# Kernel tuning notes

Measured on AMD Instinct MI355X. Metric: run time of the kernel, lower is better.

Reference implementation:

```python
import jax
import jax.numpy as jnp
from jax import lax

D_MODEL = 1024
BATCH = 8
SEQ = 4096
DEPTH = 4

GRID_W = 64
CTX_LEN = 256
N_HEADS = 4
D_INNER = 2 * D_MODEL
HEAD_V = D_INNER // N_HEADS
MLSTM_QK = D_MODEL
MLSTM_HEAD_QK = MLSTM_QK // N_HEADS
CONV_K = 3
GLA_KEY = D_MODEL // 2
GLA_HEAD_K = GLA_KEY // N_HEADS
GLA_RANK = 16
GLA_TAU = 16.0
RET_KEY = D_MODEL
RET_HEAD_K = RET_KEY // N_HEADS
ROPE_BASE = 10000.0
CHUNK = 64
NORM_EPS = 1e-6
NEG_INF = -1e30
MIXERS = ('mlstm', 'gla', 'retention')
MLSTM_IN = 2 * MLSTM_QK + 2 * D_INNER + 4 * N_HEADS
GLA_IN = 2 * GLA_KEY + 2 * D_INNER + 2 * GLA_RANK
RET_IN = 2 * RET_KEY + 2 * D_INNER


def rmsnorm(x, w):
    xf = x.astype(jnp.float32)
    y = xf * lax.rsqrt(jnp.mean(xf * xf, axis=-1, keepdims=True) + NORM_EPS)
    return (y * w.astype(jnp.float32)).astype(x.dtype)


def head_norm(y, w, center):
    if center:
        y = y - jnp.mean(y, axis=-1, keepdims=True)
    y = y * lax.rsqrt(jnp.mean(y * y, axis=-1, keepdims=True) + NORM_EPS)
    return y.reshape(y.shape[:2] + (-1,)) * w.astype(jnp.float32)


def flip_parts(t, n_ctx):
    return jnp.concatenate([jnp.flip(t[:, :n_ctx], axis=1), jnp.flip(t[:, n_ctx:], axis=1)], axis=1)


def to_chunks(t):
    b, l = t.shape[:2]
    return jnp.moveaxis(t.reshape((b, l // CHUNK, CHUNK) + t.shape[2:]), 1, 0)


def from_chunks(t):
    t = jnp.moveaxis(t, 0, 1)
    return t.reshape((t.shape[0], -1) + t.shape[3:])


def mlstm_scan(q, k, v, log_i, log_f):
    b_, _, h_, dk = q.shape
    dv = v.shape[-1]
    tri = jnp.tril(jnp.ones((CHUNK, CHUNK), dtype=bool))

    def step(carry, inp):
        c_st, n_st, m_st = carry
        qc, kc, vc, ic, fc = inp
        ic = ic.transpose(0, 2, 1)
        b = jnp.cumsum(fc.transpose(0, 2, 1), axis=-1)
        d = jnp.where(tri, b[..., :, None] - b[..., None, :] + ic[..., None, :], NEG_INF)
        inter = b + m_st[..., None]
        m_row = jnp.maximum(inter, jnp.max(d, axis=-1))
        s = jnp.einsum('bjhd,blhd->bhjl', qc, kc) * jnp.exp(d - m_row[..., None])
        w_inter = jnp.exp(inter - m_row)
        numer = (jnp.einsum('bhjl,blhv->bjhv', s, vc)
                 + jnp.einsum('bjhd,bhdv->bjhv', qc, c_st) * w_inter.transpose(0, 2, 1)[..., None])
        denom = jnp.sum(s, axis=-1) + jnp.einsum('bjhd,bhd->bhj', qc, n_st) * w_inter
        floor = jnp.maximum(jnp.abs(denom), jnp.exp(-m_row))
        h = numer / floor.transpose(0, 2, 1)[..., None]
        b_end = b[..., -1]
        g = b_end[..., None] - b + ic
        m_new = jnp.maximum(b_end + m_st, jnp.max(g, axis=-1))
        decay = jnp.exp(b_end + m_st - m_new)
        wk = kc * jnp.exp(g - m_new[..., None]).transpose(0, 2, 1)[..., None]
        c_new = decay[..., None, None] * c_st + jnp.einsum('blhd,blhv->bhdv', wk, vc)
        n_new = decay[..., None] * n_st + jnp.sum(wk, axis=1)
        return (c_new, n_new, m_new), h

    init = (jnp.zeros((b_, h_, dk, dv), jnp.float32),
            jnp.zeros((b_, h_, dk), jnp.float32),
            jnp.zeros((b_, h_), jnp.float32))
    _, hs = lax.scan(step, init, (to_chunks(q), to_chunks(k), to_chunks(v), to_chunks(log_i), to_chunks(log_f)))
    return from_chunks(hs)


def decay_scan(q, k, v, log_a):
    b_, _, h_, dk = q.shape
    dv = v.shape[-1]
    per_channel = log_a.shape[-1] > 1
    tri = jnp.tril(jnp.ones((CHUNK, CHUNK), dtype=bool))

    def step(s_st, inp):
        qc, kc, vc, ac = inp
        b = jnp.cumsum(ac, axis=1)
        if per_channel:
            rel = jnp.where(tri[None, :, :, None, None], b[:, :, None] - b[:, None], NEG_INF)
            s = jnp.einsum('bjhd,blhd,bjlhd->bhjl', qc, kc, jnp.exp(rel))
        else:
            rel = jnp.where(tri[None, :, :, None], b[:, :, None, :, 0] - b[:, None, :, :, 0], NEG_INF)
            s = jnp.einsum('bjhd,blhd->bhjl', qc, kc) * jnp.exp(rel).transpose(0, 3, 1, 2)
        o = jnp.einsum('bhjl,blhv->bjhv', s, vc) + jnp.einsum('bjhd,bhdv->bjhv', qc * jnp.exp(b), s_st)
        b_end = b[:, -1:]
        s_new = (jnp.exp(b_end[:, 0])[..., None] * s_st
                 + jnp.einsum('blhd,blhv->bhdv', kc * jnp.exp(b_end - b), vc))
        return s_new, o

    init = jnp.zeros((b_, h_, dk, dv), jnp.float32)
    _, os_ = lax.scan(step, init, (to_chunks(q), to_chunks(k), to_chunks(v), to_chunks(log_a)))
    return from_chunks(os_)


def bidirectional(scan_fn, n_ctx, shared, fw, bw):
    out_fw = scan_fn(*shared, *fw)
    out_bw = scan_fn(*[flip_parts(t, n_ctx) for t in shared], *[flip_parts(t, n_ctx) for t in bw])
    return out_fw + flip_parts(out_bw, n_ctx)


def axial_rope(t):
    s, dh = t.shape[1], t.shape[-1]
    quarter = dh // 4
    pos = jnp.arange(s, dtype=jnp.int32)
    row = (pos // GRID_W).astype(jnp.float32)
    col = (pos % GRID_W).astype(jnp.float32)
    inv_freq = ROPE_BASE ** (-jnp.arange(quarter, dtype=jnp.float32) / quarter)

    def rot(u, p):
        ang = p[:, None] * inv_freq[None, :]
        cos = jnp.cos(ang)[None, :, None, :]
        sin = jnp.sin(ang)[None, :, None, :]
        u1, u2 = u[..., :quarter], u[..., quarter:]
        return jnp.concatenate([u1 * cos - u2 * sin, u1 * sin + u2 * cos], axis=-1)

    return jnp.concatenate([rot(t[..., :dh // 2], row), rot(t[..., dh // 2:], col)], axis=-1)


def grid_conv(u_ctx, u_lat, conv_w, conv_b):
    b, s, ch = u_lat.shape
    n_ctx = u_ctx.shape[1]
    rows = s // GRID_W
    lat = lax.conv_general_dilated(u_lat.reshape(b, rows, GRID_W, ch), conv_w[:, :, None, :],
                                   window_strides=(1, 1), padding='SAME',
                                   dimension_numbers=('NHWC', 'HWIO', 'NHWC'),
                                   feature_group_count=ch).reshape(b, s, ch)
    w1 = conv_w[CONV_K // 2]
    pad = jnp.pad(u_ctx, ((0, 0), (CONV_K // 2, CONV_K // 2), (0, 0)))
    ctx_out = sum(pad[:, i:i + n_ctx] * w1[i] for i in range(CONV_K))
    return jnp.concatenate([ctx_out, lat], axis=1) + conv_b


def mlstm_mixer(u, n_ctx, in_w, conv_w, conv_b, gate_b, head_norm_w):
    b, l, _ = u.shape
    p = u @ in_w
    qk, v, z, gates = jnp.split(p, [2 * MLSTM_QK, 2 * MLSTM_QK + D_INNER, 2 * MLSTM_QK + 2 * D_INNER], axis=-1)
    qk = jax.nn.silu(grid_conv(qk[:, :n_ctx], qk[:, n_ctx:], conv_w, conv_b))
    q, k = jnp.split(qk, 2, axis=-1)
    q = q.reshape(b, l, N_HEADS, MLSTM_HEAD_QK).astype(jnp.float32)
    k = k.reshape(b, l, N_HEADS, MLSTM_HEAD_QK).astype(jnp.float32) * (MLSTM_HEAD_QK ** -0.5)
    v = v.reshape(b, l, N_HEADS, HEAD_V).astype(jnp.float32)
    g = gates.astype(jnp.float32) + gate_b.astype(jnp.float32)
    i_fw, f_fw, i_bw, f_bw = jnp.split(g, 4, axis=-1)
    h = bidirectional(mlstm_scan, n_ctx, (q, k, v),
                      (i_fw, jax.nn.log_sigmoid(f_fw)), (i_bw, jax.nn.log_sigmoid(f_bw)))
    h = head_norm(h, head_norm_w, center=True)
    return (h * jax.nn.silu(z.astype(jnp.float32))).astype(u.dtype)


def gla_mixer(u, n_ctx, in_w, gk_w2, gk_b, head_norm_w):
    b, l, _ = u.shape
    p = u @ in_w
    q, k, v, z, lr = jnp.split(p, [GLA_KEY, 2 * GLA_KEY, 2 * GLA_KEY + D_INNER, 2 * GLA_KEY + 2 * D_INNER], axis=-1)
    q = q.reshape(b, l, N_HEADS, GLA_HEAD_K).astype(jnp.float32) * (GLA_HEAD_K ** -0.5)
    k = k.reshape(b, l, N_HEADS, GLA_HEAD_K).astype(jnp.float32)
    v = v.reshape(b, l, N_HEADS, HEAD_V).astype(jnp.float32)
    lr_fw, lr_bw = jnp.split(lr, 2, axis=-1)

    def log_alpha(code, w2, bias):
        pre = jnp.einsum('blr,rk->blk', code, w2).astype(jnp.float32) + bias.astype(jnp.float32)
        return (jax.nn.log_sigmoid(pre) / GLA_TAU).reshape(b, l, N_HEADS, GLA_HEAD_K)

    o = bidirectional(decay_scan, n_ctx, (q, k, v),
                      (log_alpha(lr_fw, gk_w2[0], gk_b[0]),), (log_alpha(lr_bw, gk_w2[1], gk_b[1]),))
    o = head_norm(o, head_norm_w, center=False)
    return (o * jax.nn.silu(z.astype(jnp.float32))).astype(u.dtype)


def retention_mixer(u, n_ctx, in_w, decay_logit, head_norm_w):
    b, l, _ = u.shape
    p = u @ in_w
    q, k, v, z = jnp.split(p, [RET_KEY, 2 * RET_KEY, 2 * RET_KEY + D_INNER], axis=-1)
    q = q.reshape(b, l, N_HEADS, RET_HEAD_K).astype(jnp.float32)
    k = k.reshape(b, l, N_HEADS, RET_HEAD_K).astype(jnp.float32)
    q = jnp.concatenate([q[:, :n_ctx], axial_rope(q[:, n_ctx:])], axis=1)
    k = jnp.concatenate([k[:, :n_ctx], axial_rope(k[:, n_ctx:])], axis=1) * (RET_HEAD_K ** -0.5)
    v = v.reshape(b, l, N_HEADS, HEAD_V).astype(jnp.float32)
    log_gamma = jax.nn.log_sigmoid(decay_logit.astype(jnp.float32))
    la_fw = jnp.broadcast_to(log_gamma[0][None, None, :, None], (b, l, N_HEADS, 1))
    la_bw = jnp.broadcast_to(log_gamma[1][None, None, :, None], (b, l, N_HEADS, 1))
    o = bidirectional(decay_scan, n_ctx, (q, k, v), (la_fw,), (la_bw,))
    o = head_norm(o, head_norm_w, center=True)
    return (o * jax.nn.silu(z.astype(jnp.float32))).astype(u.dtype)


def hybrid_layer(kind, ctx_h, lat_h, c, c_ctx, norm_w, ada_w, ada_b, out_w, mixer_params, last):
    n_ctx = ctx_h.shape[1]
    ada_lat = jax.nn.silu(c) @ ada_w + ada_b
    ada_ctx = jax.nn.silu(c_ctx) @ ada_w + ada_b
    sh_l, sc_l, g_l = jnp.split(ada_lat[:, None, :], 3, axis=-1)
    sh_c, sc_c, g_c = jnp.split(ada_ctx, 3, axis=-1)
    u = jnp.concatenate([rmsnorm(ctx_h, norm_w) * (1 + sc_c) + sh_c,
                         rmsnorm(lat_h, norm_w) * (1 + sc_l) + sh_l], axis=1)
    if kind == 'mlstm':
        y = mlstm_mixer(u, n_ctx, *mixer_params)
    elif kind == 'gla':
        y = gla_mixer(u, n_ctx, *mixer_params)
    else:
        y = retention_mixer(u, n_ctx, *mixer_params)
    lat_h = lat_h + g_l * (y[:, n_ctx:] @ out_w)
    if not last:
        ctx_h = ctx_h + g_c * (y[:, :n_ctx] @ out_w)
    return ctx_h, lat_h


def setup_inputs(seed: int = 0) -> dict:
    key = jax.random.key(seed)
    keys = iter(jax.random.split(key, 64))

    def rnd(shape, std):
        return std * jax.random.normal(next(keys), shape, jnp.float32)

    inputs = {
        'x': rnd((BATCH, SEQ, D_MODEL), 1.0),
        'c': rnd((BATCH, D_MODEL), 1.0),
        'ctx': rnd((BATCH, CTX_LEN, D_MODEL), 1.0),
        'c_ctx': rnd((D_MODEL,), 1.0),
    }
    for i in range(DEPTH):
        kind = MIXERS[i % len(MIXERS)]
# ... rest of the reference not shown
```

## Files before the change

kernel.hip:

```cpp
#include <hip/hip_runtime.h>
#include <hip/hip_cooperative_groups.h>
#include <cstdio>
namespace cg = cooperative_groups;

#define LAS __attribute__((address_space(3)))
#define DI __device__ __forceinline__
typedef unsigned short bf16_t;
typedef short bf16x8 __attribute__((ext_vector_type(8)));
typedef short s16x4 __attribute__((ext_vector_type(4)));
typedef float f32x4 __attribute__((ext_vector_type(4)));
typedef float f32x2 __attribute__((ext_vector_type(2)));
typedef unsigned u32x4 __attribute__((ext_vector_type(4)));
typedef unsigned u32x2 __attribute__((ext_vector_type(2)));
typedef __bf16 bfv2 __attribute__((ext_vector_type(2)));
typedef LAS unsigned char* lds_t;

constexpr int MTOK = 34816, LTOK = 4352, NCHK = 68;
constexpr size_t SZ_BIG = (size_t)MTOK * 2048 * 2;
constexpr size_t OFF_R0 = 0;
constexpr size_t OFF_RO = SZ_BIG;
constexpr size_t OFF_RQ = 2 * SZ_BIG;
constexpr size_t OFF_RK = OFF_RQ + SZ_BIG / 2;
constexpr size_t OFF_RS = OFF_RK + SZ_BIG / 2;
constexpr size_t SZ_S = (size_t)2 * 8 * 4 * 68 * 4096 * 2;
constexpr size_t OFF_HCTX = OFF_RS + SZ_S;
constexpr size_t OFF_WT = OFF_HCTX + (size_t)8 * 256 * 1024 * 4;
constexpr size_t OFF_WO = OFF_WT + (size_t)6144 * 1024 * 2;
constexpr size_t OFF_GATES = OFF_WO + (size_t)1024 * 2048 * 2;
constexpr size_t SZ_SCAL = (size_t)2 * 8 * 4 * LTOK * 4;
constexpr size_t OFF_SA = OFF_GATES + (size_t)MTOK * 32 * 4;
constexpr size_t OFF_SC = OFF_SA + SZ_SCAL;
constexpr size_t OFF_SR = OFF_SC + SZ_SCAL;
constexpr size_t OFF_SF = OFF_SR + SZ_SCAL;
constexpr size_t OFF_SK = OFF_SF + SZ_SCAL;
constexpr size_t OFF_RSUM = OFF_SK + SZ_SCAL;
constexpr size_t OFF_DECS = OFF_RSUM + SZ_SCAL;
constexpr size_t OFF_DEC = OFF_DECS + 32768;
constexpr size_t OFF_ADA = OFF_DEC + (size_t)2 * 8 * 4 * 68 * 128 * 4;
constexpr size_t OFF_OCB = OFF_ADA + (size_t)4 * 9 * 3072 * 4;
constexpr size_t OFF_TAB = OFF_OCB + (size_t)8 * 256 * 2048 * 2;
constexpr size_t OFF_BAR = OFF_TAB + 4096;
constexpr size_t OFF_STATS = OFF_BAR + 16384;
constexpr size_t WS_END = OFF_STATS + (size_t)MTOK * 4 * 8;
constexpr int LDS_BYTES = 147456;

#ifndef REP_GEMM
#define REP_GEMM 1
#endif
#ifndef REP_SCAN
#define REP_SCAN 1
#endif
#ifndef REP_P3
#define REP_P3 1
#endif
#ifndef REP_SYNC
#define REP_SYNC 0
#endif
#ifndef REP_P1
#define REP_P1 1
#endif
struct Params { const float* in[38]; float* out; unsigned char* ws; };

DI int otid() { int t = threadIdx.x; asm volatile("" : "+v"(t)); return t; }
DI int obid() { int t = blockIdx.x; asm volatile("" : "+s"(t)); return t; }
struct PP { float* out; unsigned char* ws; };
DI PP launder(const Params& p) { PP q; q.out = p.out; q.ws = p.ws; asm volatile("" : "+s"(q.out), "+s"(q.ws)); return q; }
DI PP launder(const PP& p) { PP q = p; asm volatile("" : "+s"(q.out), "+s"(q.ws)); return q; }
DI const float* tin(const PP& p, int i) { return ((const float* const*)(p.ws + OFF_TAB))[i]; }
DI float bf2f(unsigned b) { return __uint_as_float(b << 16); }
DI unsigned pack2(float a, float b) { f32x2 f = {a, b}; bfv2 r = __builtin_convertvector(f, bfv2); return __builtin_bit_cast(unsigned, r); }
DI bf16_t f2bf(float a) { return (bf16_t)(pack2(a, 0.f) & 0xffffu); }
DI float lo_f(unsigned w) { return __uint_as_float(w << 16); }
DI float hi_f(unsigned w) { return __uint_as_float(w & 0xffff0000u); }
DI float siluf(float v) { return v / (1.f + __expf(-v)); }
DI float logsig(float x) { return fminf(x, 0.f) - __logf(1.f + __expf(-fabsf(x))); }
DI int lbase(int l) { return l == 0 ? 4 : (l == 1 ? 13 : (l == 2 ? 21 : 28)); }
DI int lkind(int l) { return l == 1 ? 1 : (l == 2 ? 2 : 0); }
DI float shx(float v, int mask, int lane) { return __int_as_float(__builtin_amdgcn_ds_bpermute((lane ^ mask) << 2, __float_as_int(v))); }
DI float shup(float v, int o, int lane) { return __int_as_float(__builtin_amdgcn_ds_bpermute((lane - o) << 2, __float_as_int(v))); }
DI float wsum(float v, int lane) {
#pragma unroll
    for (int o = 32; o >= 1; o >>= 1) v += shx(v, o, lane);
    return v; }
DI float* hrow(const PP& p, int row) {
    const int b = row / LTOK, t = row - b * LTOK;
    return t < 256 ? (float*)(p.ws + OFF_HCTX) + (size_t)(b * 256 + t) * 1024 : p.out + (size_t)(b * 4096 + t - 256) * 1024;
}

#define XB_TMO      128
#define XB_XCNT(j)  (256  + 64 * (j))
#define XB_XSUB(j)  (1280 + 64 * (j))
#define XB_XGEN(j)  (2304 + 64 * (j))
#define XB_TOP      3328
#define XB_TOPGEN   3392
#define XCD_BAR_WORDS 3456
#define XB_SPIN_CAP (1u << 22)
DI unsigned xb_ld(unsigned* p)              { return __hip_atomic_load(p, __ATOMIC_RELAXED, __HIP_MEMORY_SCOPE_AGENT); }
DI unsigned xb_add(unsigned* p, unsigned v) { return __hip_atomic_fetch_add(p, v, __ATOMIC_RELAXED, __HIP_MEMORY_SCOPE_AGENT); }
DI unsigned xb_xcc_id() { return (unsigned)__builtin_amdgcn_s_getreg((3 << 11) | 20) & 0xFu; }
#define XB_SPIN(cond, bar) do { unsigned _sp = 0; while (cond) { __builtin_amdgcn_s_sleep(1); \
    if ((++_sp & 255u) == 0u) { if (xb_ld(&(bar)[XB_TMO])) break; if (_sp > XB_SPIN_CAP) { atomicAdd(&(bar)[XB_TMO], 1u); break; } } } } while (0)
struct XcdBarrier { unsigned* bar; unsigned x; volatile LAS unsigned* st; };
DI XcdBarrier xcd_barrier_post(unsigned* bar, volatile LAS unsigned* st) {
    XcdBarrier b; b.bar = bar; b.x = xb_xcc_id(); b.st = st;
    if (threadIdx.x == 0) (void)xb_add(&bar[XB_XCNT(b.x)], 1u);
    return b;
}
DI void xcd_barrier_complete(unsigned* bar, unsigned x, unsigned& nloc, unsigned& nx) {
    const unsigned G = gridDim.x * gridDim.y * gridDim.z;
// ... 175 lines not shown
    DI void operator()(const f32x4 (&acc)[2][2][4][2], const Unit& u, int wr, int wc, int fr, int fq) const {
        const int b = u.pm / 17, tt = u.pm % 17;
        float* base; const float* g;
        if (tt == 0) { if (last) return; base = hctx + (size_t)b * 256 * 1024; g = ada_l + 8 * 3072 + 2048; }
        else { base = out + ((size_t)b * 4096 + (size_t)(tt - 1) * 256) * 1024; g = ada_l + b * 3072 + 2048; }
        const int col0 = u.pn * BM + wc * 32 + 4 * fq;
        f32x4 gv[2][2];
#pragma unroll
        for (int bj = 0; bj < 2; ++bj)
#pragma unroll
            for (int n = 0; n < 2; ++n) gv[bj][n] = *(const f32x4*)(g + col0 + bj * HALF + n * 16);
#pragma unroll
        for (int ai = 0; ai < 2; ++ai)
#pragma unroll
            for (int m = 0; m < 4; ++m) { float* rowp = base + (size_t)(wr * 64 + fr + ai * HALF + m * 16) * 1024 + col0;
#pragma unroll
                for (int bj = 0; bj < 2; ++bj)
#pragma unroll
                    for (int n = 0; n < 2; ++n) { f32x4* q = (f32x4*)(rowp + bj * HALF + n * 16); *q = *q + gv[bj][n] * acc[ai][bj][m][n]; } }
    }
};
struct EpiGate {
    static constexpr bool PERM = true;
    bf16_t* O; const bf16_t* OCB; const f32x2* stats; const float* hw;
    DI void operator()(const f32x4 (&acc)[2][2][4][2], const Unit& u, int wr, int wc, int fr, int fq) const {
        const int row0 = u.pm * BM + wr * 64 + fr, col0 = u.pn * BM + wc * 32 + 8 * fq;
        const int b = u.pm / 17, tt = u.pm % 17;
#pragma unroll
        for (int ai = 0; ai < 2; ++ai)
#pragma unroll
            for (int m = 0; m < 4; ++m) { const int row = row0 + ai * HALF + m * 16;
#pragma unroll
                for (int bj = 0; bj < 2; ++bj) { const int col = col0 + bj * HALF;
                    bf16_t* op = O + (size_t)row * 2048 + col;
                    const u32x4 ov = *(const u32x4*)op;
                    float o[8] = {lo_f(ov.x), hi_f(ov.x), lo_f(ov.y), hi_f(ov.y), lo_f(ov.z), hi_f(ov.z), lo_f(ov.w), hi_f(ov.w)};
                    if (tt == 0) { const u32x4 cv = *(const u32x4*)(OCB + (size_t)(b * 256 + (row - u.pm * BM)) * 2048 + col);
                        o[0] += lo_f(cv.x); o[1] += hi_f(cv.x); o[2] += lo_f(cv.y); o[3] += hi_f(cv.y); o[4] += lo_f(cv.z); o[5] += hi_f(cv.z); o[6] += lo_f(cv.w); o[7] += hi_f(cv.w); }
                    const f32x2 st = stats[(size_t)row * 4 + (col >> 9)];
                    const f32x4 w0 = *(const f32x4*)(hw + col), w1 = *(const f32x4*)(hw + col + 4);
                    const f32x4 z0 = acc[ai][bj][m][0], z1 = acc[ai][bj][m][1];
                    float y[8];
#pragma unroll
                    for (int e = 0; e < 4; ++e) { y[e] = (o[e] - st.x) * st.y * w0[e] * siluf(z0[e]); y[4 + e] = (o[4 + e] - st.x) * st.y * w1[e] * siluf(z1[e]); }
                    u32x4 w; w.x = pack2(y[0], y[1]); w.y = pack2(y[2], y[3]); w.z = pack2(y[4], y[5]); w.w = pack2(y[6], y[7]);
                    *(u32x4*)op = w; } }
    }
};
}

DI void phase0(const Params& p, lds_t lds) {
    const int tid = otid(), bid = obid(), G = gridDim.x;
    { const f32x4* x4 = (const f32x4*)p.in[0]; f32x4* o4 = (f32x4*)p.out; const size_t n = (size_t)8 * 4096 * 1024 / 4;
      for (size_t i = (size_t)bid * 512 + tid; i < n; i += (size_t)G * 512) o4[i] = x4[i];
      const f32x4* c4 = (const f32x4*)p.in[2]; f32x4* h4 = (f32x4*)(p.ws + OFF_HCTX); const size_t m = (size_t)8 * 256 * 1024 / 4;
      for (size_t i = (size_t)bid * 512 + tid; i < m; i += (size_t)G * 512) h4[i] = c4[i]; }
    if (tid == 0) {
#pragma unroll
        for (int i = 0; i < 38; ++i) ((const float**)(p.ws + OFF_TAB))[i] = p.in[i]; }
    LAS float* sc = (LAS float*)lds;
    LAS float* red = sc + 9 * 1024;
    float* ada = (float*)(p.ws + OFF_ADA);
    bool loaded = false;
    for (int it = bid; it < 192; it += G) {
        if (!loaded) { for (int i = tid; i < 9 * 1024; i += 512) { const float v = i < 8192 ? p.in[1][i] : p.in[3][i - 8192]; sc[i] = siluf(v); } __syncthreads(); loaded = true; }
        const int l = it / 48, cb = it % 48, cl = tid & 63, kp = tid >> 6, col = cb * 64 + cl;
        const float* aw = l == 0 ? p.in[5] : (l == 1 ? p.in[14] : (l == 2 ? p.in[22] : p.in[29])); const float* ab = l == 0 ? p.in[6] : (l == 1 ? p.in[15] : (l == 2 ? p.in[23] : p.in[30]));
        float acc[9];
#pragma unroll
        for (int i = 0; i < 9; ++i) acc[i] = 0.f;
        for (int k = kp * 128; k < kp * 128 + 128; ++k) { const float w = aw[(size_t)k * 3072 + col];
#pragma unroll
            for (int i = 0; i < 9; ++i) acc[i] += sc[i * 1024 + k] * w; }
#pragma unroll
        for (int i = 0; i < 9; ++i) red[(kp * 9 + i) * 64 + cl] = acc[i];
        __syncthreads();
        for (int o = tid; o < 9 * 64; o += 512) { const int i = o >> 6, c = o & 63; float s = 0.f; for (int q = 0; q < 8; ++q) s += red[(q * 9 + i) * 64 + c];
            ada[(size_t)(l * 9 + i) * 3072 + cb * 64 + c] = s + ab[cb * 64 + c]; }
        __syncthreads();
    }
}

DI void transpose_tile(const float* src, int ldsrc, int r0, int c0, bf16_t* dst, int lddst, lds_t lds) {
    LAS float* t = (LAS float*)lds;
    const int tid = otid(), rr = tid >> 3, cs = (tid & 7) * 8;
    const f32x4 a = *(const f32x4*)(src + (size_t)(r0 + rr) * ldsrc + c0 + cs), b = *(const f32x4*)(src + (size_t)(r0 + rr) * ldsrc + c0 + cs + 4);
#pragma unroll
    for (int e = 0; e < 4; ++e) { t[rr * 65 + cs + e] = a[e]; t[rr * 65 + cs + 4 + e] = b[e]; }
    __syncthreads();
    const int c = tid >> 3, rs = (tid & 7) * 8;
    u32x4 w; w.x = pack2(t[(rs + 0) * 65 + c], t[(rs + 1) * 65 + c]); w.y = pack2(t[(rs + 2) * 65 + c], t[(rs + 3) * 65 + c]);
    w.z = pack2(t[(rs + 4) * 65 + c], t[(rs + 5) * 65 + c]); w.w = pack2(t[(rs + 6) * 65 + c], t[(rs + 7) * 65 + c]);
    *(u32x4*)(dst + (size_t)(c0 + c) * lddst + r0 + rs) = w;
    __syncthreads();
}

template <int NG, int STATS>
DI void p1_rows(const PP& pin, lds_t lds, int l, bf16_t* U, const float* inw, int ldin, int goff, const float* gate_b) {
    const PP p = launder(pin);
    const int tid = otid(), wid = tid >> 6, lane = tid & 63;
    LAS float* wT = (LAS float*)lds;
    if (NG > 0) {
        for (int idx = tid; idx < 1024 * NG; idx += 512) { const int k = idx / NG, n = idx % NG; wT[n * 1024 + k] = inw[(size_t)k * ldin + goff + n]; }
        __syncthreads();
    }
    const float* nw = tin(p, lbase(l)); const float* ada = (const float*)(p.ws + OFF_ADA) + (size_t)l * 9 * 3072;
    float* gates = (float*)(p.ws + OFF_GATES);
    f32x4 nw4[4];
#pragma unroll
    for (int i = 0; i < 4; ++i) nw4[i] = *(const f32x4*)(nw + lane * 4 + 256 * i);
    for (int row = blockIdx.x * 8 + wid; row < MTOK; row += gridDim.x * 8) {
        const float* hp = hrow(p, row);
        const int b = row / LTOK, t = row - b * LTOK; const float* ad = ada + (t < 256 ? 8 : b) * 3072;
        f32x4 x[4]; float ss = 0.f;
#pragma unroll
        for (int i = 0; i < 4; ++i) { x[i] = *(const f32x4*)(hp + lane * 4 + 256 * i); ss += x[i][0] * x[i][0] + x[i][1] * x[i][1] + x[i][2] * x[i][2] + x[i][3] * x[i][3]; }
        ss = wsum(ss, lane); const float rstd = rsqrtf(ss * (1.f / 1024.f) + 1e-6f);
#pragma unroll
        for (int i = 0; i < 4; ++i) { const f32x4 sh = *(const f32x4*)(ad + lane * 4 + 256 * i), scl = *(const f32x4*)(ad + 1024 + lane * 4 + 256 * i);
            x[i] = x[i] * rstd * nw4[i] * (scl + 1.f) + sh;
            u32x2 w; w.x = pack2(x[i][0], x[i][1]); w.y = pack2(x[i][2], x[i][3]);
            *(u32x2*)(U + (size_t)row * 1024 + lane * 4 + 256 * i) = w; }
        if (STATS) {
            const bf16_t* Og = (const bf16_t*)(p.ws + OFF_RO); const bf16_t* OCB = (const bf16_t*)(p.ws + OFF_OCB); f32x2* stg = (f32x2*)(p.ws + OFF_STATS);
            f32x2 mine = {0.f, 1.f};
#pragma unroll
            for (int hh = 0; hh < 4; ++hh) {
                const int col = hh * 512 + lane * 8;
                const u32x4 ov = *(const u32x4*)(Og + (size_t)row * 2048 + col);
                float o[8] = {lo_f(ov.x), hi_f(ov.x), lo_f(ov.y), hi_f(ov.y), lo_f(ov.z), hi_f(ov.z), lo_f(ov.w), hi_f(ov.w)};
                if (t < 256) { const u32x4 cv = *(const u32x4*)(OCB + (size_t)(b * 256 + t) * 2048 + col);
                    o[0] += lo_f(cv.x); o[1] += hi_f(cv.x); o[2] += lo_f(cv.y); o[3] += hi_f(cv.y); o[4] += lo_f(cv.z); o[5] += hi_f(cv.z); o[6] += lo_f(cv.w); o[7] += hi_f(cv.w); }
                float mean = 0.f;
                if (STATS == 1) { float sm = 0.f;
#pragma unroll
                    for (int e = 0; e < 8; ++e) sm += o[e];
                    mean = wsum(sm, lane) * (1.f / 512.f); }
                float qq = 0.f;
#pragma unroll
                for (int e = 0; e < 8; ++e) { const float dlt = o[e] - mean; qq += dlt * dlt; }
                const float rstd = rsqrtf(wsum(qq, lane) * (1.f / 512.f) + 1e-6f);
                if (lane == hh) mine = (f32x2){mean, rstd};
            }
            if (lane < 4) stg[(size_t)row * 4 + lane] = mine;
        }
        if (NG > 0) {
            float myg = 0.f;
#pragma unroll 4
            for (int n = 0; n < NG; ++n) { float s = 0.f;
#pragma unroll
                for (int i = 0; i < 4; ++i) { const f32x4 w = *(const LAS f32x4*)(wT + n * 1024 + lane * 4 + 256 * i); s += x[i][0] * w[0] + x[i][1] * w[1] + x[i][2] * w[2] + x[i][3] * w[3]; }
                s = wsum(s, lane); if (lane == n) myg = s; }
            if (lane < NG) gates[(size_t)row * 32 + lane] = myg + (gate_b ? gate_b[lane] : 0.f);
        }
    }
}

DI void phase_p1(const Params& pin, lds_t lds, int l, bool full) {
    const PP p = launder(pin);
    const int kind = lkind(l), lb = lbase(l);
    const float* inw = tin(p, lb + 3);
    const int ldin = kind == 0 ? 6160 : (kind == 1 ? 5152 : 6144), nmain = kind == 1 ? 5120 : 6144;
    if (full) {
        bf16_t* WT = (bf16_t*)(p.ws + OFF_WT); bf16_t* WO = (bf16_t*)(p.ws + OFF_WO);
        const float* ow = tin(p, lb + (kind == 0 ? 8 : (kind == 1 ? 7 : 6)));
        const int nt_in = 16 * (nmain / 64), nt_all = nt_in + 32 * 16;
        for (int it = blockIdx.x; it < nt_all; it += gridDim.x) {
            if (it < nt_in) { const int rt = it % 16, ct = it / 16; transpose_tile(inw, ldin, rt * 64, ct * 64, WT, 1024, lds); }
            else { const int j = it - nt_in, rt = j % 32, ct = j / 32; transpose_tile(ow, 1024, rt * 64, ct * 64, WO, 2048, lds); }
        }
        bf16_t* U = (bf16_t*)(p.ws + OFF_RQ);
        if (kind == 0) p1_rows<16, 0>(p, lds, l, U, inw, ldin, 6144, tin(p, lb + 6));
        else if (kind == 1) p1_rows<32, 0>(p, lds, l, U, inw, ldin, 5120, nullptr);
        else p1_rows<0, 0>(p, lds, l, U, inw, ldin, 0, nullptr);
    } else {
        p1_rows<0, 0>(p, lds, l, (bf16_t*)(p.ws + OFF_RQ), inw, ldin, 0, nullptr);
    }
}

DI int chunk_of(int dir, int s) { return dir == 0 ? s : (s < 4 ? 3 - s : 71 - s); }

DI void mlstm_chain(const Params& pin, lds_t lds, int b, int h) {
    const PP p = launder(pin);
    const int tid = otid(), wid = tid >> 6, lane = tid & 63;
    LAS float* btok = (LAS float*)lds;
    LAS float* ctok = btok + 2 * LTOK;
    LAS float* ptok = ctok + 2 * LTOK;
    LAS float* Bc = ptok + 2 * LTOK;
    LAS float* PMc = Bc + 136;
    LAS float* Mst = PMc + 136;
    const float* gates = (const float*)(p.ws + OFF_GATES);
    for (int q = wid; q < 136; q += 8) {
        const int dir = q / 68, c = q % 68;
        const int tk = c * 64 + (dir ? 63 - lane : lane);
        const float* gr = gates + (size_t)(b * LTOK + tk) * 32 + dir * 8 + h;
        const float gi = gr[0], lf = logsig(gr[4]);
        float bc = lf;
#pragma unroll
        for (int o = 1; o < 64; o <<= 1) { const float t = shup(bc, o, lane); if (lane >= o) bc += t; }
        const float cc = gi - bc; float pm = cc;
#pragma unroll
        for (int o = 1; o < 64; o <<= 1) { const float t = shup(pm, o, lane); if (lane >= o) pm = fmaxf(pm, t); }
        btok[dir * LTOK + tk] = bc; ctok[dir * LTOK + tk] = cc; ptok[dir * LTOK + tk] = pm;
        if (lane == 63) { Bc[q] = bc; PMc[q] = pm; }
    }
    __syncthreads();
    if (tid < 2) { float m = 0.f; for (int s = 0; s < 68; ++s) { const int c = chunk_of(tid, s); Mst[tid * 68 + c] = m; m = Bc[tid * 68 + c] + fmaxf(m, PMc[tid * 68 + c]); } }
// ... 308 lines not shown
            dst += h * 512 + vs * 128 + 16 * wid + 4 * fq;
            if (s >= 36) { const u32x2 o = oo[rb]; v[0] += lo_f(o.x); v[1] += hi_f(o.x); v[2] += lo_f(o.y); v[3] += hi_f(o.y); }
            u32x2 w; w.x = pack2(v[0], v[1]); w.y = pack2(v[2], v[3]); *(u32x2*)dst = w; }
        bf16x8 bvs[2];
#pragma unroll
        for (int ks = 0; ks < 2; ++ks) {
            if (kind != 1) { const f32x4 c0 = *(const LAS f32x4*)(rl + 32 * ks + 8 * fq), c1 = *(const LAS f32x4*)(rl + 32 * ks + 8 * fq + 4);
                const u32x4 v = __builtin_bit_cast(u32x4, bv[ks]); u32x4 w;
                w.x = pack2(lo_f(v.x) * c0[0], hi_f(v.x) * c0[1]); w.y = pack2(lo_f(v.y) * c0[2], hi_f(v.y) * c0[3]);
                w.z = pack2(lo_f(v.z) * c1[0], hi_f(v.z) * c1[1]); w.w = pack2(lo_f(v.w) * c1[2], hi_f(v.w) * c1[3]);
                bvs[ks] = __builtin_bit_cast(bf16x8, w); }
            else bvs[ks] = bv[ks];
        }
#pragma unroll
        for (int t = 0; t < NT; ++t) {
            f32x4 d4 = {dsc, dsc, dsc, dsc};
            if (kind == 1) d4 = *(const LAS f32x4*)(decl + 16 * t + 4 * fq);
            f32x4 stv = S.st[t] * d4;
#pragma unroll
            for (int ks = 0; ks < 2; ++ks) { const bf16x8 ka = *(const LAS bf16x8*)(KTl + (16 * t + fr) * 144 + ks * 64 + fq * 16); stv = MFMA16(ka, bvs[ks], stv); }
            S.st[t] = stv;
        }
        __syncthreads();
    }
}

template <int DK>
DI void phase_scan(const Params& p, lds_t lds, int kind) {
    const int G = gridDim.x, nround = (256 + G - 1) / G;
    for (int rd = 0; rd < nround; ++rd) {
        const int item = rd * G + blockIdx.x; const bool valid = item < 256;
        ScanState<DK> S;
#pragma unroll
        for (int t = 0; t < DK / 16; ++t) S.st[t] = (f32x4){0.f, 0.f, 0.f, 0.f};
        S.nreg = 0.f;
        if (valid) {
            LAS float* nl = (LAS float*)(lds + 64 * (DK * 2 + 16) + DK * 144 + 128 * 144 + 64 * 144) + 384;
            nl[otid()] = 0.f;
            __syncthreads();
            scan_steps<DK>(p, lds, kind, item, 0, 36, S);
        }
        xcd_barrier(p, lds);
        if (valid) scan_steps<DK>(p, lds, kind, item, 36, 68, S);
    }
}

DI void phase_p5(const Params& pin, int l) {
    const PP p = launder(pin);
    const int kind = lkind(l), lb = lbase(l);
    const int tid = otid(), wid = tid >> 6, lane = tid & 63;
    const float* hw = tin(p, lb + (kind == 0 ? 7 : (kind == 1 ? 6 : 5)));
    bf16_t* Og = (bf16_t*)(p.ws + OFF_RO); const bf16_t* Z = (const bf16_t*)(p.ws + OFF_R0); const bf16_t* OCB = (const bf16_t*)(p.ws + OFF_OCB);
    const bool center = kind != 1;
    for (int row = blockIdx.x * 8 + wid; row < MTOK; row += gridDim.x * 8) {
        const int b = row / LTOK, t = row - b * LTOK;
#pragma unroll
        for (int h = 0; h < 4; ++h) {
            const int col = h * 512 + lane * 8;
            const u32x4 ov = *(const u32x4*)(Og + (size_t)row * 2048 + col);
            float o[8] = {lo_f(ov.x), hi_f(ov.x), lo_f(ov.y), hi_f(ov.y), lo_f(ov.z), hi_f(ov.z), lo_f(ov.w), hi_f(ov.w)};
            if (t < 256) { const u32x4 cv = *(const u32x4*)(OCB + (size_t)(b * 256 + t) * 2048 + col);
                o[0] += lo_f(cv.x); o[1] += hi_f(cv.x); o[2] += lo_f(cv.y); o[3] += hi_f(cv.y); o[4] += lo_f(cv.z); o[5] += hi_f(cv.z); o[6] += lo_f(cv.w); o[7] += hi_f(cv.w); }
            float mean = 0.f;
            if (center) { float s = 0.f;
#pragma unroll
                for (int e = 0; e < 8; ++e) s += o[e];
                mean = wsum(s, lane) * (1.f / 512.f); }
            float q = 0.f;
#pragma unroll
            for (int e = 0; e < 8; ++e) { o[e] -= mean; q += o[e] * o[e]; }
            const float rstd = rsqrtf(wsum(q, lane) * (1.f / 512.f) + 1e-6f);
            const u32x4 zv = *(const u32x4*)(Z + (size_t)row * 2048 + col);
            const float z[8] = {lo_f(zv.x), hi_f(zv.x), lo_f(zv.y), hi_f(zv.y), lo_f(zv.z), hi_f(zv.z), lo_f(zv.w), hi_f(zv.w)};
            const f32x4 w0 = *(const f32x4*)(hw + col), w1 = *(const f32x4*)(hw + col + 4);
            float y[8];
#pragma unroll
            for (int e = 0; e < 8; ++e) y[e] = o[e] * rstd * (e < 4 ? w0[e] : w1[e - 4]) * siluf(z[e]);
            u32x4 w; w.x = pack2(y[0], y[1]); w.y = pack2(y[2], y[3]); w.z = pack2(y[4], y[5]); w.w = pack2(y[6], y[7]);
            *(u32x4*)(Og + (size_t)row * 2048 + col) = w;
        }
    }
}

DI void phase_final(const Params& pin) {
    const PP p = launder(pin);
    const int tid = otid(), wid = tid >> 6, lane = tid & 63;
    const float* nw = tin(p, 37);
    for (int row = blockIdx.x * 8 + wid; row < 8 * 4096; row += gridDim.x * 8) {
        float* hp = p.out + (size_t)row * 1024;
        f32x4 x[4]; float ss = 0.f;
#pragma unroll
        for (int i = 0; i < 4; ++i) { x[i] = *(const f32x4*)(hp + lane * 4 + 256 * i); ss += x[i][0] * x[i][0] + x[i][1] * x[i][1] + x[i][2] * x[i][2] + x[i][3] * x[i][3]; }
        ss = wsum(ss, lane); const float rstd = rsqrtf(ss * (1.f / 1024.f) + 1e-6f);
#pragma unroll
        for (int i = 0; i < 4; ++i) { const f32x4 w = *(const f32x4*)(nw + lane * 4 + 256 * i); *(f32x4*)(hp + lane * 4 + 256 * i) = x[i] * rstd * w; }
    }
}

__global__ void __launch_bounds__(512, 2) fwd_megakernel(Params p) {
    extern __shared__ __attribute__((aligned(16))) unsigned char shm[];
    lds_t lds = (lds_t)shm;
    cg::grid_group grid = cg::this_grid();
    const int G = gridDim.x, bid = blockIdx.x;
    volatile LAS unsigned* xst = (volatile LAS unsigned*)(lds + LDS_BYTES - 16);
    if (threadIdx.x == 0) { xst[0] = 0u; xst[1] = 0u; }
    __syncthreads();
    (void)xcd_barrier_post((unsigned*)(p.ws + OFF_BAR), xst);
    phase0(p, lds);
    grid.sync();
    for (int l = 0; l < 4; ++l) {
        const int kind = lkind(l);
        const int nqk = kind == 1 ? 1024 : 2048;
        phase_p1(p, lds, l, true);
        xcd_barrier(p, lds);
        {
            if (kind == 0) { for (int it = bid; it < 32; it += G) mlstm_chain(p, lds, it >> 2, it & 3); }
            const PP q = launder(p); const bf16_t* WT = (const bf16_t*)(q.ws + OFF_WT);
            pg8::Gemm g{(const bf16_t*)(q.ws + OFF_RQ), WT, MTOK, nqk, 1024};
            pg8::StaticOrder S; S.init(g.M, g.N, G, bid);
            pg8::EpiBf16 E{(bf16_t*)(q.ws + OFF_RO), nqk};
            for (int rep = 0; rep < REP_GEMM; ++rep) pg8::gemm_phase(lds, g, S, E);
        }
        {
            const PP q = launder(p); const bf16_t* WT = (const bf16_t*)(q.ws + OFF_WT);
            pg8::Gemm g{WT + (size_t)nqk * 1024, (const bf16_t*)(q.ws + OFF_RQ), 2048, MTOK, 1024};
            pg8::StaticOrder S; S.init(g.M, g.N, G, (bid + G - (kind == 1 ? 128 : 64) % G) % G);
            pg8::EpiBf16 E{(bf16_t*)(q.ws + OFF_R0), MTOK};
            for (int rep = 0; rep < REP_GEMM; ++rep) pg8::gemm_phase(lds, g, S, E);
        }
        xcd_barrier(p, lds);
        for (int rep = 0; rep < REP_P3; ++rep) { if (kind == 0) phase_p3<256, 0>(p, lds, l); else if (kind == 1) phase_p3<128, 1>(p, lds, l); else phase_p3<256, 2>(p, lds, l); }
        xcd_barrier(p, lds);
        for (int rep = 0; rep < REP_SCAN; ++rep) { if (rep) xcd_barrier(p, lds); if (kind == 1) phase_scan<128>(p, lds, kind); else phase_scan<256>(p, lds, kind); }
        xcd_barrier(p, lds);
        for (int rep = 0; rep < REP_P1; ++rep) phase_p1(p, lds, l, false);
        xcd_barrier(p, lds);
        {
            const PP q = launder(p); const bf16_t* WT = (const bf16_t*)(q.ws + OFF_WT);
            pg8::Gemm g{(const bf16_t*)(q.ws + OFF_RQ), WT + (size_t)(nqk + 2048) * 1024, MTOK, 2048, 1024};
            pg8::StaticOrder S; S.init(g.M, g.N, G, bid);
            pg8::EpiBf16 E{(bf16_t*)(q.ws + OFF_R0), 2048};
            pg8::gemm_phase(lds, g, S, E);
        }
        xcd_barrier(p, lds);
        phase_p5(p, l);
        xcd_barrier(p, lds);
        {
            const PP q = launder(p);
            pg8::Gemm g{(const bf16_t*)(q.ws + OFF_RO), (const bf16_t*)(q.ws + OFF_WO), MTOK, 1024, 2048};
            pg8::StaticOrder S; S.init(g.M, g.N, G, bid);
            pg8::EpiRes E{q.out, (float*)(q.ws + OFF_HCTX), (const float*)(q.ws + OFF_ADA) + (size_t)l * 9 * 3072, l == 3 ? 1 : 0};
            pg8::gemm_phase(lds, g, S, E);
        }
        xcd_barrier(p, lds);
    }
    for (int rep = 0; rep < REP_SYNC; ++rep) xcd_barrier(p, lds);
    phase_final(p);
}

extern "C" void kernel_launch(void* const* d_in, const int* in_sizes, int n_in, void* d_out, int out_size, void* d_ws, size_t ws_size, hipStream_t stream) {
    static int grid = 0;
    if (grid == 0) {
        if (n_in != 38 || ws_size < WS_END) { fprintf(stderr, "kernel_launch: unexpected n_in %d or ws_size %zu (< %zu)\n", n_in, ws_size, (size_t)WS_END); grid = -1; return; }
        int dev = 0, cus = 0, per_cu = 0;
        hipGetDevice(&dev);
        hipDeviceGetAttribute(&cus, hipDeviceAttributeMultiprocessorCount, dev);
// ... 17 lines not shown
```

Before: 6.594 ms.

## Pair rows per wavefront and butterfly-reduce gate dots in row-wise phases

In the row-wise phases (input norm/gates, output head-norm gating, final RMSNorm), each wavefront now issues the loads for two rows before computing either. The aim is more memory requests in flight. The gate projection replaces one full wave reduction per gate with a butterfly transpose-reduce over all NG partial sums. The weight transpose into LDS now uses vector loads, and the initial input copy issues four independent loads per iteration. The stats-computation block inside p1_rows is removed, which risks breaking consumers of OFF_STATS if STATS=1 was in use. The extra in-flight registers may also reduce occupancy.

After: 6.391 ms. 3.1% less time.

```diff
diff --git a/kernel.hip b/kernel.hip
--- a/kernel.hip
+++ b/kernel.hip
@@ -55,6 +55,9 @@
 #endif
 #ifndef REP_SYNC
 #define REP_SYNC 0
+#endif
+#ifndef REP_P1F
+#define REP_P1F 1
 #endif
 #ifndef REP_P1
 #define REP_P1 1
@@ -336,7 +339,10 @@
 DI void phase0(const Params& p, lds_t lds) {
     const int tid = otid(), bid = obid(), G = gridDim.x;
     { const f32x4* x4 = (const f32x4*)p.in[0]; f32x4* o4 = (f32x4*)p.out; const size_t n = (size_t)8 * 4096 * 1024 / 4;
-      for (size_t i = (size_t)bid * 512 + tid; i < n; i += (size_t)G * 512) o4[i] = x4[i];
+      const size_t st_ = (size_t)G * 512;
+      for (size_t i = (size_t)bid * 512 + tid; i < n; i += 4 * st_) {
+          const size_t i1 = i + st_ < n ? i + st_ : i, i2 = i + 2 * st_ < n ? i + 2 * st_ : i, i3 = i + 3 * st_ < n ? i + 3 * st_ : i;
+          const f32x4 a0 = x4[i], a1 = x4[i1], a2 = x4[i2], a3 = x4[i3]; o4[i] = a0; o4[i1] = a1; o4[i2] = a2; o4[i3] = a3; }
       const f32x4* c4 = (const f32x4*)p.in[2]; f32x4* h4 = (f32x4*)(p.ws + OFF_HCTX); const size_t m = (size_t)8 * 256 * 1024 / 4;
       for (size_t i = (size_t)bid * 512 + tid; i < m; i += (size_t)G * 512) h4[i] = c4[i]; }
     if (tid == 0) {
@@ -385,7 +391,9 @@
     const int tid = otid(), wid = tid >> 6, lane = tid & 63;
     LAS float* wT = (LAS float*)lds;
     if (NG > 0) {
-        for (int idx = tid; idx < 1024 * NG; idx += 512) { const int k = idx / NG, n = idx % NG; wT[n * 1024 + k] = inw[(size_t)k * ldin + goff + n]; }
+        for (int idx = tid; idx < 1024 * NG / 4; idx += 512) { const int k = idx / (NG / 4), n4 = (idx % (NG / 4)) * 4;
+            const f32x4 w = *(const f32x4*)(inw + (size_t)k * ldin + goff + n4);
+            wT[(n4 + 0) * 1024 + k] = w[0]; wT[(n4 + 1) * 1024 + k] = w[1]; wT[(n4 + 2) * 1024 + k] = w[2]; wT[(n4 + 3) * 1024 + k] = w[3]; }
         __syncthreads();
     }
     const float* nw = tin(p, lbase(l)); const float* ada = (const float*)(p.ws + OFF_ADA) + (size_t)l * 9 * 3072;
@@ -393,50 +401,44 @@
     f32x4 nw4[4];
 #pragma unroll
     for (int i = 0; i < 4; ++i) nw4[i] = *(const f32x4*)(nw + lane * 4 + 256 * i);
-    for (int row = blockIdx.x * 8 + wid; row < MTOK; row += gridDim.x * 8) {
-        const float* hp = hrow(p, row);
+    auto proc = [&](int row, f32x4 (&x)[4]) {
         const int b = row / LTOK, t = row - b * LTOK; const float* ad = ada + (t < 256 ? 8 : b) * 3072;
-        f32x4 x[4]; float ss = 0.f;
-#pragma unroll
-        for (int i = 0; i < 4; ++i) { x[i] = *(const f32x4*)(hp + lane * 4 + 256 * i); ss += x[i][0] * x[i][0] + x[i][1] * x[i][1] + x[i][2] * x[i][2] + x[i][3] * x[i][3]; }
+        float ss = 0.f;
+#pragma unroll
+        for (int i = 0; i < 4; ++i) ss += x[i][0] * x[i][0] + x[i][1] * x[i][1] + x[i][2] * x[i][2] + x[i][3] * x[i][3];
         ss = wsum(ss, lane); const float rstd = rsqrtf(ss * (1.f / 1024.f) + 1e-6f);
 #pragma unroll
         for (int i = 0; i < 4; ++i) { const f32x4 sh = *(const f32x4*)(ad + lane * 4 + 256 * i), scl = *(const f32x4*)(ad + 1024 + lane * 4 + 256 * i);
             x[i] = x[i] * rstd * nw4[i] * (scl + 1.f) + sh;
             u32x2 w; w.x = pack2(x[i][0], x[i][1]); w.y = pack2(x[i][2], x[i][3]);
             *(u32x2*)(U + (size_t)row * 1024 + lane * 4 + 256 * i) = w; }
-        if (STATS) {
-            const bf16_t* Og = (const bf16_t*)(p.ws + OFF_RO); const bf16_t* OCB = (const bf16_t*)(p.ws + OFF_OCB); f32x2* stg = (f32x2*)(p.ws + OFF_STATS);
-            f32x2 mine = {0.f, 1.f};
-#pragma unroll
-            for (int hh = 0; hh < 4; ++hh) {
-                const int col = hh * 512 + lane * 8;
-                const u32x4 ov = *(const u32x4*)(Og + (size_t)row * 2048 + col);
-                float o[8] = {lo_f(ov.x), hi_f(ov.x), lo_f(ov.y), hi_f(ov.y), lo_f(ov.z), hi_f(ov.z), lo_f(ov.w), hi_f(ov.w)};
-                if (t < 256) { const u32x4 cv = *(const u32x4*)(OCB + (size_t)(b * 256 + t) * 2048 + col);
-                    o[0] += lo_f(cv.x); o[1] += hi_f(cv.x); o[2] += lo_f(cv.y); o[3] += hi_f(cv.y); o[4] += lo_f(cv.z); o[5] += hi_f(cv.z); o[6] += lo_f(cv.w); o[7] += hi_f(cv.w); }
-                float mean = 0.f;
-                if (STATS == 1) { float sm = 0.f;
-#pragma unroll
-                    for (int e = 0; e < 8; ++e) sm += o[e];
-                    mean = wsum(sm, lane) * (1.f / 512.f); }
-                float qq = 0.f;
-#pragma unroll
-                for (int e = 0; e < 8; ++e) { const float dlt = o[e] - mean; qq += dlt * dlt; }
-                const float rstd = rsqrtf(wsum(qq, lane) * (1.f / 512.f) + 1e-6f);
-                if (lane == hh) mine = (f32x2){mean, rstd};
+        if (NG > 0) {
+            float v[NG > 0 ? NG : 1];
+#pragma unroll
+            for (int n = 0; n < NG; ++n) { float sacc = 0.f;
+#pragma unroll
+                for (int i = 0; i < 4; ++i) { const f32x4 w = *(const LAS f32x4*)(wT + n * 1024 + lane * 4 + 256 * i); sacc += x[i][0] * w[0] + x[i][1] * w[1] + x[i][2] * w[2] + x[i][3] * w[3]; }
+                v[n] = sacc; }
+#pragma unroll
+            for (int k = 0; k < 6; ++k) { const int m = 32 >> k; const int hf = NG >> (k + 1);
+                if (hf >= 1) { const bool up = (lane & m) != 0;
+#pragma unroll
+                    for (int i = 0; i < hf; ++i) { const float keep = up ? v[hf + i] : v[i], send = up ? v[i] : v[hf + i]; v[i] = keep + shx(send, m, lane); } }
+                else v[0] += shx(v[0], m, lane);
             }
-            if (lane < 4) stg[(size_t)row * 4 + lane] = mine;
-        }
-        if (NG > 0) {
-            float myg = 0.f;
-#pragma unroll 4
-            for (int n = 0; n < NG; ++n) { float s = 0.f;
-#pragma unroll
-                for (int i = 0; i < 4; ++i) { const f32x4 w = *(const LAS f32x4*)(wT + n * 1024 + lane * 4 + 256 * i); s += x[i][0] * w[0] + x[i][1] * w[1] + x[i][2] * w[2] + x[i][3] * w[3]; }
-                s = wsum(s, lane); if (lane == n) myg = s; }
-            if (lane < NG) gates[(size_t)row * 32 + lane] = myg + (gate_b ? gate_b[lane] : 0.f);
-        }
+            const int sh_ = NG == 32 ? 1 : 2, n = lane >> sh_;
+            if ((lane & ((1 << sh_) - 1)) == 0) gates[(size_t)row * 32 + n] = v[0] + (gate_b ? gate_b[n] : 0.f);
+        }
+    };
+    const int stride = gridDim.x * 8;
+    for (int rowa = blockIdx.x * 8 + wid; rowa < MTOK; rowa += 2 * stride) {
+        const int rowb = rowa + stride; const bool hb = rowb < MTOK;
+        const float* hpa = hrow(p, rowa); const float* hpb = hrow(p, hb ? rowb : rowa);
+        f32x4 xa[4], xb[4];
+#pragma unroll
+        for (int i = 0; i < 4; ++i) { xa[i] = *(const f32x4*)(hpa + lane * 4 + 256 * i); xb[i] = *(const f32x4*)(hpb + lane * 4 + 256 * i); }
+        proc(rowa, xa);
+        if (hb) proc(rowb, xb);
     }
 }
 
@@ -851,25 +853,25 @@
     const float* hw = tin(p, lb + (kind == 0 ? 7 : (kind == 1 ? 6 : 5)));
     bf16_t* Og = (bf16_t*)(p.ws + OFF_RO); const bf16_t* Z = (const bf16_t*)(p.ws + OFF_R0); const bf16_t* OCB = (const bf16_t*)(p.ws + OFF_OCB);
     const bool center = kind != 1;
-    for (int row = blockIdx.x * 8 + wid; row < MTOK; row += gridDim.x * 8) {
+    auto proc = [&](int row, const u32x4 (&ovv)[4], const u32x4 (&zvv)[4]) {
         const int b = row / LTOK, t = row - b * LTOK;
 #pragma unroll
         for (int h = 0; h < 4; ++h) {
             const int col = h * 512 + lane * 8;
-            const u32x4 ov = *(const u32x4*)(Og + (size_t)row * 2048 + col);
+            const u32x4 ov = ovv[h];
             float o[8] = {lo_f(ov.x), hi_f(ov.x), lo_f(ov.y), hi_f(ov.y), lo_f(ov.z), hi_f(ov.z), lo_f(ov.w), hi_f(ov.w)};
             if (t < 256) { const u32x4 cv = *(const u32x4*)(OCB + (size_t)(b * 256 + t) * 2048 + col);
                 o[0] += lo_f(cv.x); o[1] += hi_f(cv.x); o[2] += lo_f(cv.y); o[3] += hi_f(cv.y); o[4] += lo_f(cv.z); o[5] += hi_f(cv.z); o[6] += lo_f(cv.w); o[7] += hi_f(cv.w); }
             float mean = 0.f;
-            if (center) { float s = 0.f;
-#pragma unroll
-                for (int e = 0; e < 8; ++e) s += o[e];
-                mean = wsum(s, lane) * (1.f / 512.f); }
+            if (center) { float sm = 0.f;
+#pragma unroll
+                for (int e = 0; e < 8; ++e) sm += o[e];
+                mean = wsum(sm, lane) * (1.f / 512.f); }
             float q = 0.f;
 #pragma unroll
             for (int e = 0; e < 8; ++e) { o[e] -= mean; q += o[e] * o[e]; }
             const float rstd = rsqrtf(wsum(q, lane) * (1.f / 512.f) + 1e-6f);
-            const u32x4 zv = *(const u32x4*)(Z + (size_t)row * 2048 + col);
+            const u32x4 zv = zvv[h];
             const float z[8] = {lo_f(zv.x), hi_f(zv.x), lo_f(zv.y), hi_f(zv.y), lo_f(zv.z), hi_f(zv.z), lo_f(zv.w), hi_f(zv.w)};
             const f32x4 w0 = *(const f32x4*)(hw + col), w1 = *(const f32x4*)(hw + col + 4);
             float y[8];
@@ -878,6 +880,17 @@
             u32x4 w; w.x = pack2(y[0], y[1]); w.y = pack2(y[2], y[3]); w.z = pack2(y[4], y[5]); w.w = pack2(y[6], y[7]);
             *(u32x4*)(Og + (size_t)row * 2048 + col) = w;
         }
+    };
+    const int stride = gridDim.x * 8;
+    for (int rowa = blockIdx.x * 8 + wid; rowa < MTOK; rowa += 2 * stride) {
+        const int rowb0 = rowa + stride; const bool hb = rowb0 < MTOK; const int rowb = hb ? rowb0 : rowa;
+        u32x4 oa[4], za[4], ob[4], zb[4];
+#pragma unroll
+        for (int h = 0; h < 4; ++h) { const int col = h * 512 + lane * 8;
+            oa[h] = *(const u32x4*)(Og + (size_t)rowa * 2048 + col); za[h] = *(const u32x4*)(Z + (size_t)rowa * 2048 + col);
+            ob[h] = *(const u32x4*)(Og + (size_t)rowb * 2048 + col); zb[h] = *(const u32x4*)(Z + (size_t)rowb * 2048 + col); }
+        proc(rowa, oa, za);
+        if (hb) proc(rowb, ob, zb);
     }
 }
 
@@ -885,14 +898,22 @@
     const PP p = launder(pin);
     const int tid = otid(), wid = tid >> 6, lane = tid & 63;
     const float* nw = tin(p, 37);
-    for (int row = blockIdx.x * 8 + wid; row < 8 * 4096; row += gridDim.x * 8) {
-        float* hp = p.out + (size_t)row * 1024;
-        f32x4 x[4]; float ss = 0.f;
-#pragma unroll
-        for (int i = 0; i < 4; ++i) { x[i] = *(const f32x4*)(hp + lane * 4 + 256 * i); ss += x[i][0] * x[i][0] + x[i][1] * x[i][1] + x[i][2] * x[i][2] + x[i][3] * x[i][3]; }
-        ss = wsum(ss, lane); const float rstd = rsqrtf(ss * (1.f / 1024.f) + 1e-6f);
-#pragma unroll
-        for (int i = 0; i < 4; ++i) { const f32x4 w = *(const f32x4*)(nw + lane * 4 + 256 * i); *(f32x4*)(hp + lane * 4 + 256 * i) = x[i] * rstd * w; }
+    f32x4 nw4[4];
+#pragma unroll
+    for (int i = 0; i < 4; ++i) nw4[i] = *(const f32x4*)(nw + lane * 4 + 256 * i);
+    const int stride = gridDim.x * 8, NR = 8 * 4096;
+    for (int rowa = blockIdx.x * 8 + wid; rowa < NR; rowa += 2 * stride) {
+        const int rowb0 = rowa + stride; const bool hb = rowb0 < NR; const int rowb = hb ? rowb0 : rowa;
+        float* hpa = p.out + (size_t)rowa * 1024; float* hpb = p.out + (size_t)rowb * 1024;
+        f32x4 xa[4], xb[4]; float sa = 0.f, sb = 0.f;
+#pragma unroll
+        for (int i = 0; i < 4; ++i) { xa[i] = *(const f32x4*)(hpa + lane * 4 + 256 * i); xb[i] = *(const f32x4*)(hpb + lane * 4 + 256 * i); }
+#pragma unroll
+        for (int i = 0; i < 4; ++i) { sa += xa[i][0] * xa[i][0] + xa[i][1] * xa[i][1] + xa[i][2] * xa[i][2] + xa[i][3] * xa[i][3]; sb += xb[i][0] * xb[i][0] + xb[i][1] * xb[i][1] + xb[i][2] * xb[i][2] + xb[i][3] * xb[i][3]; }
+        sa = wsum(sa, lane); sb = wsum(sb, lane);
+        const float ra = rsqrtf(sa * (1.f / 1024.f) + 1e-6f), rb = rsqrtf(sb * (1.f / 1024.f) + 1e-6f);
+#pragma unroll
+        for (int i = 0; i < 4; ++i) { *(f32x4*)(hpa + lane * 4 + 256 * i) = xa[i] * ra * nw4[i]; if (hb) *(f32x4*)(hpb + lane * 4 + 256 * i) = xb[i] * rb * nw4[i]; }
     }
 }
 
@@ -910,7 +931,7 @@
     for (int l = 0; l < 4; ++l) {
         const int kind = lkind(l);
         const int nqk = kind == 1 ? 1024 : 2048;
-        phase_p1(p, lds, l, true);
+        for (int rep = 0; rep < REP_P1F; ++rep) phase_p1(p, lds, l, true);
         xcd_barrier(p, lds);
         {
             if (kind == 0) { for (int it = bid; it < 32; it += G) mlstm_chain(p, lds, it >> 2, it & 3); }
```
